# Kernel tuning notes

Measured on AMD Instinct MI355X. Metric: run time of the kernel, lower is better.

The kernel has to match this reference:

```python
"""Hybrid bidirectional encoder layer (Hymba-style parallel head groups).

One combined input projection feeds two token mixers that read the same
pre-RMSNormed input:
  A) differential attention (4 heads, two softmax maps per head, learned lambda)
  B) windowed grouped-query attention (8 q heads / 2 kv heads, +-128 window,
     learned per-head sink logit), evaluated in banded 128-query blocks.
Both mixers use QK RMS-norm and a shared T5 relative-position bias table
(32 bidirectional log-spaced buckets, one column per attention head).
Their outputs are concatenated and sent through one output projection.
The channel mixer is a gated MLP with a centred depthwise conv (width 3)
on the gate branch before SiLU.

Inputs : x_prompt (BATCH, SEQ, D_MODEL), x_sample (DEC_BATCH, DEC_SEQ, D_MODEL)
Outputs: (y_prompt (BATCH, SEQ, D_MODEL), y_sample (DEC_BATCH, DEC_SEQ, D_MODEL))
"""
import math
import jax, jax.numpy as jnp
from jax import lax

D_MODEL = 1024
BATCH = 8
SEQ = 2048
DEPTH = 1
DEC_BATCH = 16
DEC_SEQ = 2048

HEAD_DIM = 64
DIFF_HEADS = 4
WIN_HEADS = 8
WIN_KV_HEADS = 2
WIN_GROUP = WIN_HEADS // WIN_KV_HEADS
WINDOW = 128
BLOCK = 128
N_BUCKETS = 32
MAX_DISTANCE = 128
N_BIAS_HEADS = DIFF_HEADS + WIN_HEADS
D_FF = 2816
CONV_WIDTH = 3
EPS = 1e-6
NEG_INF = -1e30

DIFF_QK_W = DIFF_HEADS * 2 * HEAD_DIM
DIFF_V_W = DIFF_HEADS * 2 * HEAD_DIM
WIN_Q_W = WIN_HEADS * HEAD_DIM
WIN_KV_W = WIN_KV_HEADS * HEAD_DIM
D_IN = 2 * DIFF_QK_W + DIFF_V_W + WIN_Q_W + 2 * WIN_KV_W
D_MIX = DIFF_V_W + WIN_Q_W
SPLIT_POINTS = (DIFF_QK_W, 2 * DIFF_QK_W, 2 * DIFF_QK_W + DIFF_V_W,
                2 * DIFF_QK_W + DIFF_V_W + WIN_Q_W,
                2 * DIFF_QK_W + DIFF_V_W + WIN_Q_W + WIN_KV_W)


def rms_norm(x, g):
    xf = x.astype(jnp.float32)
    y = xf * lax.rsqrt(jnp.mean(xf * xf, axis=-1, keepdims=True) + EPS)
    return (y * g.astype(jnp.float32)).astype(x.dtype)


def rel_bucket(rel):
    """T5 bidirectional relative-position bucket; rel = key_pos - query_pos."""
    nb = N_BUCKETS // 2
    max_exact = nb // 2
    ret = jnp.where(rel > 0, nb, 0)
    n = jnp.abs(rel)
    nf = jnp.maximum(n, 1).astype(jnp.float32)
    large = max_exact + (jnp.log(nf / max_exact) / math.log(MAX_DISTANCE / max_exact)
                         * (nb - max_exact)).astype(jnp.int32)
    large = jnp.minimum(large, nb - 1)
    return ret + jnp.where(n < max_exact, n, large)


def diff_attention(q, k, v, bias_table, lam):
    """q,k: (B,S,H,2,D) normed; v: (B,S,H,2D). Dense bidirectional, swept in query blocks."""
    B, S = q.shape[0], q.shape[1]
    nb = S // BLOCK
    scale = HEAD_DIM ** -0.5
    table = bias_table[:, :DIFF_HEADS]
    kpos = jnp.arange(S)
    qb = q.reshape(B, nb, BLOCK, DIFF_HEADS, 2, HEAD_DIM).transpose(1, 0, 2, 3, 4, 5)
    lam32 = lam.astype(jnp.float32)

    def one_block(args):
        n, qblk = args
        qpos = n * BLOCK + jnp.arange(BLOCK)
        bias = table[rel_bucket(kpos[None, :] - qpos[:, None])]
        s = jnp.einsum('bqhmd,bkhmd->bhmqk', qblk, k).astype(jnp.float32) * scale
        s = s + bias.transpose(2, 0, 1)[None, :, None].astype(jnp.float32)
        p = jax.nn.softmax(s, axis=-1)
        a = p[:, :, 0] - lam32 * p[:, :, 1]
        return jnp.einsum('bhqk,bkhe->bqhe', a.astype(v.dtype), v)

    out = lax.map(one_block, (jnp.arange(nb), qb))
    return out.transpose(1, 0, 2, 3, 4).reshape(B, S, DIFF_HEADS, 2 * HEAD_DIM)


def window_attention(q, k, v, bias_table, sink):
    """q: (B,S,HQ,D); k,v: (B,S,HKV,D). Banded blocks, +-WINDOW, sink logit per head."""
    B, S = q.shape[0], q.shape[1]
    nb = S // BLOCK
    scale = HEAD_DIM ** -0.5
    qb = q.reshape(B, nb, BLOCK, WIN_KV_HEADS, WIN_GROUP, HEAD_DIM)

    def band(t):
        tp = jnp.pad(t, ((0, 0), (BLOCK, BLOCK), (0, 0), (0, 0)))
        tp = tp.reshape(B, nb + 2, BLOCK, WIN_KV_HEADS, HEAD_DIM)
        return jnp.concatenate([tp[:, :-2], tp[:, 1:-1], tp[:, 2:]], axis=2)

    kb, vb = band(k), band(v)
    qi = jnp.arange(BLOCK)
    kj = jnp.arange(3 * BLOCK) - BLOCK
    rel = kj[None, :] - qi[:, None]
    bias = bias_table[rel_bucket(rel)][..., DIFF_HEADS:]
    bias = bias.transpose(2, 0, 1).reshape(WIN_KV_HEADS, WIN_GROUP, BLOCK, 3 * BLOCK)
    kpos = jnp.arange(nb)[:, None] * BLOCK + kj[None, :]
    valid = ((jnp.abs(rel) <= WINDOW)[None]
             & (kpos >= 0)[:, None, :] & (kpos < S)[:, None, :])
    s = jnp.einsum('bnqhgd,bnkhd->bnhgqk', qb, kb).astype(jnp.float32) * scale
    s = s + bias[None, None].astype(jnp.float32)
    s = jnp.where(valid[None, :, None, None], s, NEG_INF)
    sink_col = jnp.broadcast_to(
        sink.astype(jnp.float32).reshape(1, 1, WIN_KV_HEADS, WIN_GROUP, 1, 1),
        s.shape[:-1] + (1,))
    p = jax.nn.softmax(jnp.concatenate([s, sink_col], axis=-1), axis=-1)[..., :-1]
    out = jnp.einsum('bnhgqk,bnkhd->bnqhgd', p.astype(v.dtype), vb)
    return out.reshape(B, S, WIN_HEADS * HEAD_DIM)


def dwconv_centered(u, w, b):
    """Depthwise conv over positions, width CONV_WIDTH, centred, zero padded. u: (B,S,C)."""
    S = u.shape[1]
    pad = CONV_WIDTH // 2
    up = jnp.pad(u, ((0, 0), (pad, pad), (0, 0)))
    return sum(up[:, i:i + S] * w[i] for i in range(CONV_WIDTH)) + b


def encoder_layer(x, layer_idx, norm_attn_g, w_in, diff_q_norm_g, diff_k_norm_g,
                  diff_lambda_q1, diff_lambda_k1, diff_lambda_q2, diff_lambda_k2,
                  diff_subln_g, win_q_norm_g, win_k_norm_g, win_sink, rel_bias,
                  w_out, norm_ffn_g, w_gate, w_up, conv_w, conv_b, w_down):
    B, S = x.shape[0], x.shape[1]
    h = rms_norm(x, norm_attn_g)
    proj = h @ w_in
    dq, dk, dv, wq, wk, wv = jnp.split(proj, SPLIT_POINTS, axis=-1)

    dq = rms_norm(dq.reshape(B, S, DIFF_HEADS, 2, HEAD_DIM), diff_q_norm_g)
    dk = rms_norm(dk.reshape(B, S, DIFF_HEADS, 2, HEAD_DIM), diff_k_norm_g)
    dv = dv.reshape(B, S, DIFF_HEADS, 2 * HEAD_DIM)
    lam_init = 0.8 - 0.6 * math.exp(-0.3 * layer_idx)
    lam = (jnp.exp(jnp.sum(diff_lambda_q1.astype(jnp.float32) * diff_lambda_k1.astype(jnp.float32)))
           - jnp.exp(jnp.sum(diff_lambda_q2.astype(jnp.float32) * diff_lambda_k2.astype(jnp.float32)))
           + lam_init)
    o_a = diff_attention(dq, dk, dv, rel_bias, lam)
    o_a = (rms_norm(o_a, diff_subln_g) * (1.0 - lam_init)).reshape(B, S, DIFF_V_W)

    wq = rms_norm(wq.reshape(B, S, WIN_HEADS, HEAD_DIM), win_q_norm_g)
    wk = rms_norm(wk.reshape(B, S, WIN_KV_HEADS, HEAD_DIM), win_k_norm_g)
    wv = wv.reshape(B, S, WIN_KV_HEADS, HEAD_DIM)
    o_b = window_attention(wq, wk, wv, rel_bias, win_sink)

    x = x + jnp.concatenate([o_a, o_b], axis=-1) @ w_out

    h = rms_norm(x, norm_ffn_g)
    u = dwconv_centered(h @ w_gate, conv_w, conv_b)
    x = x + (jax.nn.silu(u) * (h @ w_up)) @ w_down
    return x


def setup_inputs(seed: int = 0) -> dict:
    key = jax.random.key(seed)
    ks = jax.random.split(key, 22)
    f32 = jnp.float32

    def nrm(k, shape, scale):
        return jax.random.normal(k, shape, f32) * scale

    def gain(k, shape):
        return 1.0 + 0.05 * jax.random.normal(k, shape, f32)

    return {
        'x_prompt': nrm(ks[0], (BATCH, SEQ, D_MODEL), 1.0),
        'x_sample': nrm(ks[1], (DEC_BATCH, DEC_SEQ, D_MODEL), 1.0),
        'norm_attn_g': gain(ks[2], (DEPTH, D_MODEL)),
        'w_in': nrm(ks[3], (DEPTH, D_MODEL, D_IN), D_MODEL ** -0.5),
        'diff_q_norm_g': gain(ks[4], (DEPTH, HEAD_DIM)),
        'diff_k_norm_g': gain(ks[5], (DEPTH, HEAD_DIM)),
        'diff_lambda_q1': nrm(ks[6], (DEPTH, HEAD_DIM), 0.1),
        'diff_lambda_k1': nrm(ks[7], (DEPTH, HEAD_DIM), 0.1),
        'diff_lambda_q2': nrm(ks[8], (DEPTH, HEAD_DIM), 0.1),
        'diff_lambda_k2': nrm(ks[9], (DEPTH, HEAD_DIM), 0.1),
        'diff_subln_g': gain(ks[10], (DEPTH, 2 * HEAD_DIM)),
        'win_q_norm_g': gain(ks[11], (DEPTH, HEAD_DIM)),
        'win_k_norm_g': gain(ks[12], (DEPTH, HEAD_DIM)),
        'win_sink': nrm(ks[13], (DEPTH, WIN_HEADS), 0.5),
        'rel_bias': nrm(ks[14], (N_BUCKETS, N_BIAS_HEADS), 0.5),
        'w_out': nrm(ks[15], (DEPTH, D_MIX, D_MODEL), D_MIX ** -0.5),
        'norm_ffn_g': gain(ks[16], (DEPTH, D_MODEL)),
        'w_gate': nrm(ks[17], (DEPTH, D_MODEL, D_FF), D_MODEL ** -0.5),
        'w_up': nrm(ks[18], (DEPTH, D_MODEL, D_FF), D_MODEL ** -0.5),
        'conv_w': nrm(ks[19], (DEPTH, CONV_WIDTH, D_FF), CONV_WIDTH ** -0.5),
        'conv_b': nrm(ks[20], (DEPTH, D_FF), 0.02),
        'w_down': nrm(ks[21], (DEPTH, D_FF, D_MODEL), D_FF ** -0.5),
    }


def reference(x_prompt, x_sample, norm_attn_g, w_in, diff_q_norm_g, diff_k_norm_g,
              diff_lambda_q1, diff_lambda_k1, diff_lambda_q2, diff_lambda_k2,
              diff_subln_g, win_q_norm_g, win_k_norm_g, win_sink, rel_bias,
              w_out, norm_ffn_g, w_gate, w_up, conv_w, conv_b, w_down):
    def run(x):
        for l in range(DEPTH):
            x = encoder_layer(
                x, l, norm_attn_g[l], w_in[l], diff_q_norm_g[l], diff_k_norm_g[l],
                diff_lambda_q1[l], diff_lambda_k1[l], diff_lambda_q2[l], diff_lambda_k2[l],
                diff_subln_g[l], win_q_norm_g[l], win_k_norm_g[l], win_sink[l], rel_bias,
                w_out[l], norm_ffn_g[l], w_gate[l], w_up[l], conv_w[l], conv_b[l], w_down[l])
        return x

    y_prompt = run(x_prompt)
    y_sample = run(x_sample)
    return (y_prompt, y_sample)
```

## Files before the change

### kernel.hip

```cpp
#include <hip/hip_runtime.h>
#include <hip/hip_bf16.h>
#include <cstdio>
#include <cstdint>

#ifndef MK_N_LAUNCHES
#define MK_N_LAUNCHES 1
#endif

#define LAS __attribute__((address_space(3)))
#define GAS __attribute__((address_space(1)))
typedef unsigned short bf16_t;
typedef short bf16x8 __attribute__((ext_vector_type(8)));
typedef short s16x4 __attribute__((ext_vector_type(4)));
typedef float f32x2 __attribute__((ext_vector_type(2)));
typedef float f32x4 __attribute__((ext_vector_type(4)));
typedef float f32x16 __attribute__((ext_vector_type(16)));
typedef unsigned u32x2 __attribute__((ext_vector_type(2)));
typedef unsigned u32x4 __attribute__((ext_vector_type(4)));
typedef __bf16 bf16x2_t __attribute__((ext_vector_type(2)));

constexpr int DM = 1024, SEQ = 2048, NSEQ = 24, NTOK = NSEQ * SEQ, TOK_P = 8 * SEQ;
constexpr int DIN = 2304, DFF = 2816;
constexpr int C_DQ = 0, C_DK = 512, C_DV = 1024, C_WQ = 1536, C_WK = 2048, C_WV = 2176;
constexpr int NBH = 12;
constexpr float EPS = 1e-6f, LOG2E = 1.4426950408889634f, QSCALE = 0.125f * LOG2E;
constexpr float LAM_INIT = 0.2f;
constexpr int NWAVES = 8;

__device__ __forceinline__ unsigned cvtpk(float lo, float hi) { f32x2 v = {lo, hi}; bf16x2_t b = __builtin_convertvector(v, bf16x2_t); return __builtin_bit_cast(unsigned, b); }
__device__ __forceinline__ u32x4 pack8(f32x4 a, f32x4 b) { u32x4 w; w.x = cvtpk(a[0], a[1]); w.y = cvtpk(a[2], a[3]); w.z = cvtpk(b[0], b[1]); w.w = cvtpk(b[2], b[3]); return w; }
__device__ __forceinline__ float dot4(f32x4 a) { return (a[0] * a[0] + a[1] * a[1]) + (a[2] * a[2] + a[3] * a[3]); }

namespace pg8 {
constexpr int BM = 256, BK = 64, HALF = 128, HTB = HALF * BK * 2, STAGE_BYTES = 8 * HTB, NXCD = 8, WGM = 8;
__host__ __device__ __forceinline__ int lds_byte(int r, int c) { const int st = (r >> 4) * 2 + (c >> 5), rr = r & 15, cc = c & 31, ob = rr * 64 + cc * 2; return st * 1024 + (ob ^ (((ob >> 9) & 1) << 5)); }
__host__ __device__ __forceinline__ void stage_rc(int b, int& R, int& C) { const int st = b / 1024, sb = b % 1024, swz = sb ^ (((sb >> 9) & 1) << 5); R = (st >> 1) * 16 + swz / 64; C = (st & 1) * 32 + (swz % 64) / 2; }
__host__ __device__ __forceinline__ int perm32(int rho) { const int n = rho >> 4, i = rho & 15; return 8 * (i >> 2) + 4 * n + (i & 3); }

typedef int v4i32_t __attribute__((ext_vector_type(4)));
struct Unit { int pm, pn; };
struct Gemm { const bf16_t* A; const bf16_t* Bt; int K; int arows; };

struct StaticOrder {
    int nM, nN, nwg, G, c, rev;
    __device__ void init(int nM_, int nN_, int G_, int c_, int rev_ = 0) { nM = nM_; nN = nN_; nwg = nM * nN; G = G_; c = c_; rev = rev_; }
    __device__ bool next(int i, Unit& u) const {
        const int nr = (nwg - c + G - 1) / G; if (i >= nr) return false;
// ... 42 lines not shown
                v00 = v00 * rn * gv[0][0]; v01 = v01 * rn * gv[0][1]; v10 = v10 * rn * gv[1][0]; v11 = v11 * rn * gv[1][1];
                bf16_t* rowp = base + (size_t)(ai * HALF + m * 16) * DIN;
                const u32x4 pa = pack8(v00, v01), pb = pack8(v10, v11);
                u32x4 px; px.x = (unsigned)__builtin_amdgcn_mov_dpp((int)pb.x, 0x128, 0xf, 0xf, true); px.y = (unsigned)__builtin_amdgcn_mov_dpp((int)pb.y, 0x128, 0xf, 0xf, true);
                px.z = (unsigned)__builtin_amdgcn_mov_dpp((int)pb.z, 0x128, 0xf, 0xf, true); px.w = (unsigned)__builtin_amdgcn_mov_dpp((int)pb.w, 0x128, 0xf, 0xf, true);
                const bool hi8 = (fr & 8) != 0;
                bf16_t* r1p = base + (size_t)(ai * HALF + m * 16 - (hi8 ? 8 : 0)) * DIN + (hi8 ? 32 : 0);
                bf16_t* r2p = base + (size_t)(ai * HALF + m * 16 + (hi8 ? 0 : 8)) * DIN + (hi8 ? 0 : 32);
                *(u32x4*)(r1p) = hi8 ? px : pa; *(u32x4*)(r2p) = hi8 ? pa : px;
            }
    }
};

struct EpiOut {
    static constexpr bool PERM = true;
    const bf16_t* __restrict__ xb; const float* __restrict__ rms; bf16_t* __restrict__ x1b; float* __restrict__ ssq; LAS float* xl;
    __device__ __forceinline__ void pre(const Unit&, int, int) const {}
    __device__ __forceinline__ void operator()(const f32x4 (&acc)[2][2][4][2], const Unit& u, int wr, int wc, int fr, int fq, int lane) const {
        asm volatile("" : "+v"(fr), "+v"(fq));
        const int rowbase = u.pm * BM;
        const int col0 = u.pn * BM + wc * 64 + 8 * fq;
        const bool hi8 = (fr & 8) != 0;
#pragma unroll
        for (int ai = 0; ai < 2; ++ai) {
            u32x4 xv[4][2]; float rr[4];
#pragma unroll
            for (int m = 0; m < 4; ++m) { const size_t row = (size_t)(rowbase + ai * HALF + wr * 64 + m * 16 + fr);
                rr[m] = rms[row];
#pragma unroll
                for (int bj = 0; bj < 2; ++bj) xv[m][bj] = *(const u32x4*)(xb + row * DM + col0 + bj * 32); }
#pragma unroll
            for (int m = 0; m < 4; ++m) {
                const int rl = ai * HALF + wr * 64 + m * 16 + fr; float s = 0.f; u32x4 pk[2];
#pragma unroll
                for (int bj = 0; bj < 2; ++bj) { const u32x4 w = xv[m][bj];
                    f32x4 x0, x1;
                    x0[0] = __uint_as_float(w.x << 16); x0[1] = __uint_as_float(w.x & 0xffff0000u); x0[2] = __uint_as_float(w.y << 16); x0[3] = __uint_as_float(w.y & 0xffff0000u);
                    x1[0] = __uint_as_float(w.z << 16); x1[1] = __uint_as_float(w.z & 0xffff0000u); x1[2] = __uint_as_float(w.w << 16); x1[3] = __uint_as_float(w.w & 0xffff0000u);
                    const f32x4 o0 = x0 * rr[m] + acc[ai][bj][m][0], o1 = x1 * rr[m] + acc[ai][bj][m][1];
                    pk[bj] = pack8(o0, o1);
                    s += dot4(o0) + dot4(o1); }
                u32x4 px; px.x = (unsigned)__builtin_amdgcn_mov_dpp((int)pk[1].x, 0x128, 0xf, 0xf, true); px.y = (unsigned)__builtin_amdgcn_mov_dpp((int)pk[1].y, 0x128, 0xf, 0xf, true);
                px.z = (unsigned)__builtin_amdgcn_mov_dpp((int)pk[1].z, 0x128, 0xf, 0xf, true); px.w = (unsigned)__builtin_amdgcn_mov_dpp((int)pk[1].w, 0x128, 0xf, 0xf, true);
                bf16_t* r1p = x1b + (size_t)(rowbase + rl - (hi8 ? 8 : 0)) * DM + col0 + (hi8 ? 32 : 0);
                bf16_t* r2p = x1b + (size_t)(rowbase + rl + (hi8 ? 0 : 8)) * DM + col0 + (hi8 ? 0 : 32);
                *(u32x4*)(r1p) = hi8 ? px : pk[0]; *(u32x4*)(r2p) = hi8 ? pk[0] : px;
                s += __shfl_xor(s, 16); s += __shfl_xor(s, 32);
                if (fq == 0) xl[rl * 4 + wc] = s;
            }
        }
        asm volatile("s_waitcnt lgkmcnt(0)" ::: "memory"); __builtin_amdgcn_s_barrier(); asm volatile("" ::: "memory");
        const int t = (wr * 4 + wc) * 64 + lane;
        if (t < 256) { const f32x4 q = *(const LAS f32x4*)(xl + t * 4); ssq[(size_t)(rowbase + t) * 4 + u.pn] = (q[0] + q[1]) + (q[2] + q[3]); }
    }
};

__device__ __forceinline__ float dpp8(float x) { return __builtin_bit_cast(float, __builtin_amdgcn_mov_dpp(__builtin_bit_cast(int, x), 0x128, 0xf, 0xf, true)); }
struct EpiDown {
    static constexpr bool PERM = true;
    const bf16_t* __restrict__ x1b; float* __restrict__ out;
    __device__ __forceinline__ void pre(const Unit&, int, int) const {}
    __device__ __forceinline__ void operator()(const f32x4 (&acc)[2][2][4][2], const Unit& u, int wr, int wc, int fr, int fq, int lane) const {
        const int col0 = u.pn * BM + wc * 32 + 8 * fq; const bool hi8 = (fr & 8) != 0;
        u32x4 w[2][4][2];
#pragma unroll
        for (int ai = 0; ai < 2; ++ai)
#pragma unroll
            for (int m = 0; m < 4; ++m) { const size_t off = (size_t)(u.pm * BM + ai * HALF + wr * 64 + m * 16 + fr) * DM + col0;
// ... 576 lines not shown
        for (int i = 0; i < 4; ++i) { const u32x4 v = *(const LAS u32x4*)(sl + i * 512); *(u32x4*)(Ow + (long)i * 8 * DM) = v; }
        asm volatile("s_waitcnt lgkmcnt(0)" ::: "memory");
    }
    asm volatile("s_waitcnt lgkmcnt(0)" ::: "memory"); __syncthreads();
}
#undef SBAR
#undef KSW
}

constexpr size_t MiB = 1u << 20;
constexpr size_t WS_CTL = 0, CTL_ZERO_BYTES = 64 * 1024;
constexpr size_t WS_W1 = 1 * MiB;
constexpr size_t WS_W2 = WS_W1 + (size_t)DIN * DM * 2;
constexpr size_t WS_W3 = WS_W2 + (size_t)DM * DM * 2;
constexpr size_t WS_W4 = WS_W3 + (size_t)2 * DFF * DM * 2;
constexpr size_t WS_SSQ = 24 * MiB;
constexpr size_t WS_XB = 28 * MiB;
constexpr size_t WS_RSTD1 = 27 * MiB;
constexpr size_t WS_FA = 25 * MiB;
constexpr size_t WS_X1Q = WS_XB;
constexpr size_t WS_XQ = 436 * MiB;
constexpr size_t WS_FX = 26 * MiB;
constexpr int CW_WMAX1 = 13824, CW_W1CNT = 16200;
constexpr int CW_WMAX = 8192;
constexpr size_t WS_OB = 340 * MiB;
constexpr size_t WS_PROJ = 124 * MiB;
constexpr size_t WS_X1B = 125 * MiB;
constexpr size_t WS_ACT = 222 * MiB;
constexpr size_t WS_END = WS_ACT + (size_t)NTOK * DFF * 2;
static_assert(WS_OB + (size_t)NTOK * DM * 2 <= WS_XQ && WS_XQ + (size_t)NTOK * DM <= WS_END && WS_PROJ + (size_t)NTOK * DIN * 2 <= WS_XQ, "d_ws map");
static_assert(CW_WMAX + 2 * DFF <= CW_WMAX1 && CW_WMAX1 + DIN <= CW_W1CNT && CW_W1CNT * 4 < CTL_ZERO_BYTES && WS_FA + (size_t)NTOK * 4 <= WS_FX && WS_FX + (size_t)NTOK * 4 <= WS_RSTD1 && WS_SSQ + (size_t)NTOK * 16 <= WS_FA && WS_FA + (size_t)NTOK * 4 <= WS_RSTD1, "d_ws map");
static_assert(WS_W4 + (size_t)DM * DFF * 2 <= WS_SSQ && WS_SSQ + (size_t)NTOK * 64 <= WS_XB && WS_XB + (size_t)NTOK * DM * 2 <= WS_PROJ, "d_ws map");
static_assert(WS_X1B + (size_t)(NTOK + 256) * DM * 2 <= WS_ACT && WS_PROJ + (size_t)NTOK * DIN * 2 <= WS_OB && WS_OB + (size_t)NTOK * DM * 2 <= WS_END && WS_SSQ + (size_t)NTOK * 16 <= WS_RSTD1 && WS_RSTD1 + (size_t)NTOK * 4 <= WS_XB, "d_ws map");
constexpr int CW_BAR = 1024;

constexpr int RING_BYTES = 131072, EPX_OFF = RING_BYTES, LDS_BYTES = 163840, MISC_OFF = LDS_BYTES - 512;
static_assert(att::D_END <= MISC_OFF && att::W_END <= MISC_OFF && EPX_OFF + 22528 <= MISC_OFF, "LDS map");

typedef GAS unsigned gu32;
#define RLX_AGENT __ATOMIC_RELAXED, __HIP_MEMORY_SCOPE_AGENT
#define LDS_WAIT() asm volatile("s_waitcnt lgkmcnt(0)" ::: "memory")

#define XB_TMO      128
#define XB_XCNT(j)  (256  + 64 * (j))
#define XB_XSUB(j)  (1280 + 64 * (j))
#define XB_XGEN(j)  (2304 + 64 * (j))
#define XB_TOP      3328
#define XB_TOPGEN   3392
#define XCD_BAR_WORDS 3456
// ... 73 lines not shown
        u32x4 o; o.x = pk2(s[0 * 33], s[1 * 33]); o.y = pk2(s[2 * 33], s[3 * 33]); o.z = pk2(s[4 * 33], s[5 * 33]); o.w = pk2(s[6 * 33], s[7 * 33]);
        *(u32x4*)(WT + (size_t)(nrow0 + n) * K + k0 + 8 * c) = o; }
    LDS_WAIT(); asm volatile("" ::: "memory");
}

__device__ __forceinline__ void absmax_item(const float* W, int ld, int cbase, int k0, unsigned* wmax, const float* fold, int lane) {
    float wv[32];
#pragma unroll
    for (int i = 0; i < 32; ++i) wv[i] = W[(size_t)(k0 + 2 * i + (lane >> 5)) * ld + cbase + (lane & 31)];
    float m = 0.f;
#pragma unroll
    for (int i = 0; i < 32; ++i) m = __builtin_fmaxf(m, __builtin_fabsf(wv[i] * fold[k0 + 2 * i + (lane >> 5)]));
    m = __builtin_fmaxf(m, __shfl_xor(m, 32));
    if (lane < 32) (void)__hip_atomic_fetch_max(wmax + lane, __float_as_uint(m), __ATOMIC_RELAXED, __HIP_MEMORY_SCOPE_AGENT);
}
__device__ __forceinline__ unsigned q4(float a, float b, float c, float d) {
    const unsigned ua = __float_as_uint(a + 12582912.0f), ub = __float_as_uint(b + 12582912.0f), uc = __float_as_uint(c + 12582912.0f), ud = __float_as_uint(d + 12582912.0f);
    return (ua & 0xffu) | ((ub & 0xffu) << 8) | ((uc & 0xffu) << 16) | (ud << 24);
}
__device__ __forceinline__ void quant_item(const float* W, int ld, int cbase, int K, int k0, signed char* WQ, int nrow0, const float* fold, const unsigned* wmax, LAS float* scr, int lane) {
    float wv[32];
#pragma unroll
    for (int i = 0; i < 32; ++i) wv[i] = W[(size_t)(k0 + 2 * i + (lane >> 5)) * ld + cbase + (lane & 31)];
    const float am = __uint_as_float(__hip_atomic_load(wmax + (lane & 31), __ATOMIC_RELAXED, __HIP_MEMORY_SCOPE_AGENT)); const float inv = am > 0.f ? 127.0f / am : 0.f;
#pragma unroll
    for (int i = 0; i < 32; ++i) { const int kk = 2 * i + (lane >> 5); scr[kk * 33 + (lane & 31)] = wv[i] * fold[k0 + kk] * inv; }
    LDS_WAIT(); asm volatile("" ::: "memory");
    const int n = lane >> 1, c = lane & 1; const LAS float* sp = scr + (32 * c) * 33 + n;
    u32x4 o0, o1;
    o0.x = q4(sp[0 * 33], sp[1 * 33], sp[2 * 33], sp[3 * 33]);     o0.y = q4(sp[4 * 33], sp[5 * 33], sp[6 * 33], sp[7 * 33]);
    o0.z = q4(sp[8 * 33], sp[9 * 33], sp[10 * 33], sp[11 * 33]);   o0.w = q4(sp[12 * 33], sp[13 * 33], sp[14 * 33], sp[15 * 33]);
    o1.x = q4(sp[16 * 33], sp[17 * 33], sp[18 * 33], sp[19 * 33]); o1.y = q4(sp[20 * 33], sp[21 * 33], sp[22 * 33], sp[23 * 33]);
    o1.z = q4(sp[24 * 33], sp[25 * 33], sp[26 * 33], sp[27 * 33]); o1.w = q4(sp[28 * 33], sp[29 * 33], sp[30 * 33], sp[31 * 33]);
    u32x4* dst = (u32x4*)(WQ + (size_t)(nrow0 + n) * K + k0 + 32 * c);
// ... 1 lines not shown
    LDS_WAIT(); asm volatile("" ::: "memory");
}

struct Args { const float* in[22]; float* out; unsigned char* ws; int ph_lo, ph_hi, li, pad; };

__global__ void __launch_bounds__(NWAVES * 64, 2) hymba_fwd(Args args) {
    extern __shared__ __attribute__((aligned(16))) unsigned char lds_raw[];
    LAS unsigned char* lds = (LAS unsigned char*)lds_raw;
    volatile LAS unsigned* MISC = (volatile LAS unsigned*)(lds + MISC_OFF);
    const int tid = threadIdx.x, lane = tid & 63, wave = __builtin_amdgcn_readfirstlane(tid >> 6);
    const int G = gridDim.x; const int bx = blockIdx.x; const int vcu = (G % 8 == 0) ? (bx % 8) * (G / 8) + bx / 8 : bx;
    unsigned char* ws = args.ws;
    unsigned* ctl = (unsigned*)(ws + WS_CTL);
    const float* xp = args.in[0]; const float* xs = args.in[1];
    bf16_t* W1 = (bf16_t*)(ws + WS_W1); bf16_t* W2 = (bf16_t*)(ws + WS_W2); bf16_t* W3 = (bf16_t*)(ws + WS_W3); bf16_t* W4 = (bf16_t*)(ws + WS_W4);
    float* SSQ = (float*)(ws + WS_SSQ); bf16_t* XB = (bf16_t*)(ws + WS_XB); bf16_t* PROJ = (bf16_t*)(ws + WS_PROJ); bf16_t* X1B = (bf16_t*)(ws + WS_X1B); bf16_t* ACT = (bf16_t*)(ws + WS_ACT);
    bf16_t* OB = (bf16_t*)(ws + WS_OB); float* RMS1 = (float*)(ws + WS_RSTD1);
    signed char* XQ = (signed char*)(ws + WS_XQ); float* FX = (float*)(ws + WS_FX); signed char* W1Q = (signed char*)(ws + WS_W1);
    for (int u = tid; u < 128; u += NWAVES * 64) ((LAS unsigned*)(lds + MISC_OFF))[u] = 0u;
    __syncthreads();
    XcdBarrier bar; bar.bar = ctl + CW_BAR + args.li * XCD_BAR_WORDS; bar.x = 0; bar.st = nullptr;
    if (MK_N_LAUNCHES != 6) bar = xcd_barrier_post(ctl + CW_BAR + args.li * XCD_BAR_WORDS, MISC + 8);
    const int lo = args.ph_lo, hi_ph = args.ph_hi;
#ifndef ONLY_PHASE
#define ONLY_PHASE -1
#endif
#define IN(k) ((ONLY_PHASE < 0 || ONLY_PHASE == (k)) && lo <= (k) && (k) < hi_ph)
#define BOTH(k) (IN(k) && IN((k) + 1))
#define GRID_BAR() do { if (MK_N_LAUNCHES != 6) xcd_barrier(bar); } while (0)

    if (IN(0)) {
        LAS float* scr = (LAS float*)(lds + wave * 16384);
        const int gw = vcu * NWAVES + wave, NGW = G * NWAVES;
        constexpr int I1 = (DM / 64) * (DIN / 32), I2 = (DM / 64) * (DM / 32), I3 = (DM / 64) * (2 * DFF / 32), I4 = (DFF / 64) * (DM / 32);
        for (int it = gw; it < I1 + I2 + I3 + I4; it += NGW) {
            int r = it;
            if (r < I1) { const int nblk = DIN / 32, kb = r / nblk, nb = r % nblk, n0 = 32 * nb, pn = n0 >> 8, p = n0 & 255, bj = p >> 7, wc = (p & 127) >> 5;
                absmax_item(args.in[3], DIN, 256 * pn + 64 * wc + 32 * bj, 64 * kb, ctl + CW_WMAX1 + n0, args.in[2], lane);
                __builtin_amdgcn_fence(__ATOMIC_RELEASE, "agent"); if (lane == 0) (void)__hip_atomic_fetch_add(ctl + CW_W1CNT, 1u, __ATOMIC_RELAXED, __HIP_MEMORY_SCOPE_AGENT); continue; } r -= I1;
            if (r < I2) { const int nblk = DM / 32, kb = r / nblk, nb = r % nblk;
                const int n0 = 32 * nb, pn = n0 >> 8, p = n0 & 255, bj = p >> 7, wc = (p & 127) >> 5;
                transpose_item(args.in[15], DM, 256 * pn + 64 * wc + 32 * bj, DM, 64 * kb, W2, n0, args.in[10], 127, 1.0f - LAM_INIT, 512, scr, lane); continue; } r -= I2;
            if (r < I3) { const int nblk = 2 * DFF / 32, kb = r / nblk, nb = r % nblk, n0 = 32 * nb, pn = n0 >> 8, p = n0 & 255, bj = p >> 7, e0 = p & 127;
                absmax_item(bj ? args.in[18] : args.in[17], DFF, 128 * pn + e0, 64 * kb, ctl + CW_WMAX + n0, args.in[16], lane); continue; } r -= I3;
            { const int nblk = DM / 32, kb = r / nblk, nb = r % nblk;
                transpose_item(args.in[21], DM, 32 * nb, DFF, 64 * kb, W4, 32 * nb, nullptr, 0, 1.f, 0, scr, lane); }
        }
        for (int m = gw; m < NTOK; m += 4 * NGW) {
            f32x4 v[4][4]; float ss[4]; int mr[4];
#pragma unroll
            for (int q = 0; q < 4; ++q) { int mm = m + q * NGW; mr[q] = mm; if (mm >= NTOK) mm = m;
                const float* xr = mm < TOK_P ? xp + (size_t)mm * DM : xs + (size_t)(mm - TOK_P) * DM;
#pragma unroll
                for (int j = 0; j < 4; ++j) v[q][j] = __builtin_nontemporal_load((const f32x4*)xr + 64 * j + lane); }
// ... 10 lines not shown
            for (int q = 0; q < 4; ++q) { float a = 0.f;
#pragma unroll
                for (int j = 0; j < 4; ++j) a = __builtin_fmaxf(__builtin_fmaxf(a, __builtin_fmaxf(__builtin_fabsf(v[q][j][0]), __builtin_fabsf(v[q][j][1]))), __builtin_fmaxf(__builtin_fabsf(v[q][j][2]), __builtin_fabsf(v[q][j][3])));
                am[q] = a; }
#pragma unroll
            for (int o = 1; o < 64; o <<= 1) {
#pragma unroll
                for (int q = 0; q < 4; ++q) am[q] = __builtin_fmaxf(am[q], __shfl_xor(am[q], o)); }
#pragma unroll
            for (int q = 0; q < 4; ++q) if (mr[q] < NTOK) { const float ms = ss[q] * (1.f / DM) + EPS; const float r = __builtin_amdgcn_rsqf(ms);
                { const float inv = am[q] > 0.f ? 127.0f / am[q] : 0.f;
                  unsigned* oq = (unsigned*)(XQ + (size_t)mr[q] * DM) + lane;
#pragma unroll
                  for (int j = 0; j < 4; ++j) oq[64 * j] = q4(v[q][j][0] * inv, v[q][j][1] * inv, v[q][j][2] * inv, v[q][j][3] * inv);
                  if (lane == 0) FX[mr[q]] = am[q] * r * (1.0f / 127.0f); }
                if (lane == 0) RMS1[mr[q]] = ms * r;
                u32x2* o8 = (u32x2*)(XB + (size_t)mr[q] * DM) + lane;
#pragma unroll
                for (int j = 0; j < 4; ++j) { u32x2 w; w.x = cvtpk(v[q][j][0] * r, v[q][j][1] * r); w.y = cvtpk(v[q][j][2] * r, v[q][j][3] * r); o8[64 * j] = w; } }
        }
        { unsigned sp = 0; while (__builtin_amdgcn_readfirstlane(__hip_atomic_load(ctl + CW_W1CNT, __ATOMIC_RELAXED, __HIP_MEMORY_SCOPE_AGENT)) < (unsigned)I1) { __builtin_amdgcn_s_sleep(2); if (++sp > (1u << 22)) break; }
          __builtin_amdgcn_fence(__ATOMIC_ACQUIRE, "agent"); }
        for (int r = gw; r < I1; r += NGW) { const int nblk = DIN / 32, kb = r / nblk, nb = r % nblk, n0 = 32 * nb, pn = n0 >> 8, p = n0 & 255, bj = p >> 7, wc = (p & 127) >> 5;
            quant_item(args.in[3], DIN, 256 * pn + 64 * wc + 32 * bj, DM, 64 * kb, W1Q, n0, args.in[2], ctl + CW_WMAX1 + n0, scr, lane); }
        if (BOTH(0)) GRID_BAR();
    }

    if (IN(1)) {
        pg8::Gemm g{(const bf16_t*)XQ, (const bf16_t*)W1Q, DM / 2, 256}; pg8::StaticOrder S; S.init(NTOK / 256, DIN / 256, G, bx);
        { LAS float* gl = (LAS float*)(lds + EPX_OFF);
          if (tid < 256) { const int v = tid >> 6, d = tid & 63; gl[tid] = (v == 0 ? args.in[4] : v == 1 ? args.in[5] : v == 2 ? args.in[11] : args.in[12])[d]; }
          LDS_WAIT(); __syncthreads(); }
        pg8::EpiProj E{PROJ, (const LAS float*)(lds + EPX_OFF), FX, (const float*)(ctl + CW_WMAX1)};
        pg8::gemm_phase<pg8::EpiProj, pg8::StaticOrder, true, true, true>(lds, g, S, E);
// ... 10 lines not shown
        const float lam = ((const LAS float*)(lds + MISC_OFF))[16];
        const int per = (768 + G - 1) / G;
#ifndef NO_DIFF
        for (int i = 0; i < per; ++i) { const int u = vcu * per + i; if (u < 768) { const int bh = u >> 3, qb = u & 7;
            att::diff_unit(bh >> 2, bh & 3, qb, PROJ, OB, (LAS char*)lds, lam, args.in[14]); } }
#endif
#ifndef NO_WIN
        for (int i = 0; i < per; ++i) { const int u = vcu * per + i; if (u < 768) { const int bk = u >> 4, qb = u & 15;
            att::win_unit(bk >> 1, bk & 1, qb, PROJ, OB, (LAS char*)lds, args.in[14], args.in[13]); } }
#endif
        if (BOTH(2)) GRID_BAR();
    }

    if (IN(3)) {
        pg8::Gemm g{OB, W2, DM, 256}; pg8::StaticOrder S; S.init(NTOK / 256, DM / 256, G, bx);
        pg8::EpiOut E{XB, RMS1, X1B, SSQ, (LAS float*)(lds + EPX_OFF)};
        pg8::gemm_phase<pg8::EpiOut, pg8::StaticOrder>(lds, g, S, E);
        if (BOTH(3)) GRID_BAR();
    }

    if (IN(4)) {
        signed char* W3Q = (signed char*)(ws + WS_W3); signed char* X1Q = (signed char*)(ws + WS_X1Q); float* FA = (float*)(ws + WS_FA);
        {
            LAS float* scr = (LAS float*)(lds + wave * 16384);
            const int gw = vcu * NWAVES + wave, NGW = G * NWAVES;
            constexpr int I3 = (DM / 64) * (2 * DFF / 32);
            for (int r = gw; r < I3; r += NGW) { const int nblk = 2 * DFF / 32, kb = r / nblk, nb = r % nblk, n0 = 32 * nb, pn = n0 >> 8, p = n0 & 255, bj = p >> 7, e0 = p & 127;
                quant_item(bj ? args.in[18] : args.in[17], DFF, 128 * pn + e0, DM, 64 * kb, W3Q, n0, args.in[16], ctl + CW_WMAX + n0, scr, lane); }
            for (int m = gw; m < NTOK; m += 4 * NGW) {
                u32x4 va[4], vb[4]; int mr[4];
#pragma unroll
                for (int q = 0; q < 4; ++q) { int mm = m + q * NGW; mr[q] = mm; if (mm >= NTOK) mm = m;
                    const u32x4* xr = (const u32x4*)(X1B + (size_t)mm * DM) + 2 * lane; va[q] = xr[0]; vb[q] = xr[1]; }
#pragma unroll
                for (int q = 0; q < 4; ++q) {
                    const unsigned w[8] = {va[q].x, va[q].y, va[q].z, va[q].w, vb[q].x, vb[q].y, vb[q].z, vb[q].w};
                    float f[16]; float am = 0.f;
#pragma unroll
                    for (int j = 0; j < 8; ++j) { f[2 * j] = __uint_as_float(w[j] << 16); f[2 * j + 1] = __uint_as_float(w[j] & 0xffff0000u); am = __builtin_fmaxf(am, __builtin_fmaxf(__builtin_fabsf(f[2 * j]), __builtin_fabsf(f[2 * j + 1]))); }
#pragma unroll
                    for (int o = 1; o < 64; o <<= 1) am = __builtin_fmaxf(am, __shfl_xor(am, o));
                    if (mr[q] < NTOK) { const float inv = am > 0.f ? 127.0f / am : 0.f;
                        u32x4 o; o.x = q4(f[0] * inv, f[1] * inv, f[2] * inv, f[3] * inv); o.y = q4(f[4] * inv, f[5] * inv, f[6] * inv, f[7] * inv);
                        o.z = q4(f[8] * inv, f[9] * inv, f[10] * inv, f[11] * inv); o.w = q4(f[12] * inv, f[13] * inv, f[14] * inv, f[15] * inv);
                        ((u32x4*)(X1Q + (size_t)mr[q] * DM))[lane] = o;
                        if (lane == 0) { const f32x4 qs = *(const f32x4*)(SSQ + (size_t)mr[q] * 4); const float ssum = (qs[0] + qs[1]) + (qs[2] + qs[3]);
                            FA[mr[q]] = __builtin_amdgcn_rsqf(ssum * (1.0f / DM) + EPS) * am * (1.0f / 127.0f); } }
                }
            }
        }
        GRID_BAR();
        pg8::Gemm g{(const bf16_t*)(X1Q - DM), (const bf16_t*)W3Q, DM / 2, 254}; pg8::StaticOrder S; S.init(194, 2 * DFF / 256, G, bx);
        pg8::EpiFfn E{ACT, FA, (const float*)(ctl + CW_WMAX), args.in[19], args.in[20], (LAS float*)(lds + EPX_OFF)};
        pg8::gemm_phase<pg8::EpiFfn, pg8::StaticOrder, true, true, true>(lds, g, S, E);
        if (BOTH(4)) GRID_BAR();
    }

    if (IN(5)) {
        pg8::Gemm g{ACT, W4, DFF, 256}; pg8::StaticOrder S; S.init(NTOK / 256, DM / 256, G, bx, 1);
        pg8::EpiDown E{X1B, args.out};
        pg8::gemm_phase<pg8::EpiDown, pg8::StaticOrder>(lds, g, S, E);
    }
#undef IN
#undef BOTH
#undef GRID_BAR
}
// ... 34 lines not shown
```

Baseline: 1.346 ms.

## Fuse FFN-input int8 quantization into out-projection epilogue with per-row-block counters

The out-projection GEMM epilogue now reads the fp32 residual input directly instead of a precomputed bf16 normalized copy, computes the row sum-of-squares and absmax, and exchanges them across the four column tiles through global slots plus a per-row-block atomic counter. It then quantizes the residual output to int8 and writes the FFN scale factors. This removes the separate quantization pass, one grid barrier, and the bf16 XB/RMS1 writes in the earlier stage. The cost is a spin-wait inside the GEMM epilogue that depends on all four column tiles of a row block being co-resident. The workspace layout is also reshuffled, and one release fence is replaced by a vmcnt wait.

```diff
diff --git a/kernel.hip b/kernel.hip
--- a/kernel.hip
+++ b/kernel.hip
@@ -31,6 +31,10 @@
 __device__ __forceinline__ u32x4 pack8(f32x4 a, f32x4 b) { u32x4 w; w.x = cvtpk(a[0], a[1]); w.y = cvtpk(a[2], a[3]); w.z = cvtpk(b[0], b[1]); w.w = cvtpk(b[2], b[3]); return w; }
 __device__ __forceinline__ float dot4(f32x4 a) { return (a[0] * a[0] + a[1] * a[1]) + (a[2] * a[2] + a[3] * a[3]); }
 
+__device__ __forceinline__ unsigned q4(float a, float b, float c, float d) {
+    const unsigned ua = __float_as_uint(a + 12582912.0f), ub = __float_as_uint(b + 12582912.0f), uc = __float_as_uint(c + 12582912.0f), ud = __float_as_uint(d + 12582912.0f);
+    return (ua & 0xffu) | ((ub & 0xffu) << 8) | ((uc & 0xffu) << 16) | (ud << 24);
+}
 namespace pg8 {
 constexpr int BM = 256, BK = 64, HALF = 128, HTB = HALF * BK * 2, STAGE_BYTES = 8 * HTB, NXCD = 8, WGM = 8;
 __host__ __device__ __forceinline__ int lds_byte(int r, int c) { const int st = (r >> 4) * 2 + (c >> 5), rr = r & 15, cc = c & 31, ob = rr * 64 + cc * 2; return st * 1024 + (ob ^ (((ob >> 9) & 1) << 5)); }
@@ -103,31 +107,35 @@
 
 struct EpiOut {
     static constexpr bool PERM = true;
-    const bf16_t* __restrict__ xb; const float* __restrict__ rms; bf16_t* __restrict__ x1b; float* __restrict__ ssq; LAS float* xl;
+    const float* __restrict__ xp; const float* __restrict__ xsm; bf16_t* __restrict__ x1b; LAS float* xl;
+    signed char* x1q; float* fa; float* xs; unsigned* cnt;
     __device__ __forceinline__ void pre(const Unit&, int, int) const {}
-    __device__ __forceinline__ void operator()(const f32x4 (&acc)[2][2][4][2], const Unit& u, int wr, int wc, int fr, int fq, int lane) const {
+    __device__ __forceinline__ void operator()(f32x4 (&acc)[2][2][4][2], const Unit& u, int wr, int wc, int fr, int fq, int lane) const {
         asm volatile("" : "+v"(fr), "+v"(fq));
         const int rowbase = u.pm * BM;
         const int col0 = u.pn * BM + wc * 64 + 8 * fq;
         const bool hi8 = (fr & 8) != 0;
+        const float* xrow0 = rowbase < TOK_P ? xp + (size_t)rowbase * DM : xsm + (size_t)(rowbase - TOK_P) * DM;
 #pragma unroll
         for (int ai = 0; ai < 2; ++ai) {
-            u32x4 xv[4][2]; float rr[4];
-#pragma unroll
-            for (int m = 0; m < 4; ++m) { const size_t row = (size_t)(rowbase + ai * HALF + wr * 64 + m * 16 + fr);
-                rr[m] = rms[row];
-#pragma unroll
-                for (int bj = 0; bj < 2; ++bj) xv[m][bj] = *(const u32x4*)(xb + row * DM + col0 + bj * 32); }
+            f32x4 xv[4][2][2];
+#pragma unroll
+            for (int m = 0; m < 4; ++m) { const float* xr = xrow0 + (size_t)(ai * HALF + wr * 64 + m * 16 + fr) * DM + col0;
+#pragma unroll
+                for (int bj = 0; bj < 2; ++bj) { xv[m][bj][0] = *(const f32x4*)(xr + bj * 32); xv[m][bj][1] = *(const f32x4*)(xr + bj * 32 + 4); } }
 #pragma unroll
             for (int m = 0; m < 4; ++m) {
-                const int rl = ai * HALF + wr * 64 + m * 16 + fr; float s = 0.f; u32x4 pk[2];
-#pragma unroll
-                for (int bj = 0; bj < 2; ++bj) { const u32x4 w = xv[m][bj];
-                    f32x4 x0, x1;
-                    x0[0] = __uint_as_float(w.x << 16); x0[1] = __uint_as_float(w.x & 0xffff0000u); x0[2] = __uint_as_float(w.y << 16); x0[3] = __uint_as_float(w.y & 0xffff0000u);
-                    x1[0] = __uint_as_float(w.z << 16); x1[1] = __uint_as_float(w.z & 0xffff0000u); x1[2] = __uint_as_float(w.w << 16); x1[3] = __uint_as_float(w.w & 0xffff0000u);
-                    const f32x4 o0 = x0 * rr[m] + acc[ai][bj][m][0], o1 = x1 * rr[m] + acc[ai][bj][m][1];
+                const int rl = ai * HALF + wr * 64 + m * 16 + fr; float s = 0.f, am = 0.f; u32x4 pk[2];
+#pragma unroll
+                for (int bj = 0; bj < 2; ++bj) {
+                    const f32x4 o0 = xv[m][bj][0] + acc[ai][bj][m][0], o1 = xv[m][bj][1] + acc[ai][bj][m][1];
                     pk[bj] = pack8(o0, o1);
+                    f32x4 b0, b1;
+                    b0[0] = __uint_as_float(pk[bj].x << 16); b0[1] = __uint_as_float(pk[bj].x & 0xffff0000u); b0[2] = __uint_as_float(pk[bj].y << 16); b0[3] = __uint_as_float(pk[bj].y & 0xffff0000u);
+                    b1[0] = __uint_as_float(pk[bj].z << 16); b1[1] = __uint_as_float(pk[bj].z & 0xffff0000u); b1[2] = __uint_as_float(pk[bj].w << 16); b1[3] = __uint_as_float(pk[bj].w & 0xffff0000u);
+                    acc[ai][bj][m][0] = b0; acc[ai][bj][m][1] = b1;
+#pragma unroll
+                    for (int i = 0; i < 4; ++i) am = __builtin_fmaxf(am, __builtin_fmaxf(__builtin_fabsf(b0[i]), __builtin_fabsf(b1[i])));
                     s += dot4(o0) + dot4(o1); }
                 u32x4 px; px.x = (unsigned)__builtin_amdgcn_mov_dpp((int)pk[1].x, 0x128, 0xf, 0xf, true); px.y = (unsigned)__builtin_amdgcn_mov_dpp((int)pk[1].y, 0x128, 0xf, 0xf, true);
                 px.z = (unsigned)__builtin_amdgcn_mov_dpp((int)pk[1].z, 0x128, 0xf, 0xf, true); px.w = (unsigned)__builtin_amdgcn_mov_dpp((int)pk[1].w, 0x128, 0xf, 0xf, true);
@@ -135,12 +143,41 @@
                 bf16_t* r2p = x1b + (size_t)(rowbase + rl + (hi8 ? 0 : 8)) * DM + col0 + (hi8 ? 0 : 32);
                 *(u32x4*)(r1p) = hi8 ? px : pk[0]; *(u32x4*)(r2p) = hi8 ? pk[0] : px;
                 s += __shfl_xor(s, 16); s += __shfl_xor(s, 32);
-                if (fq == 0) xl[rl * 4 + wc] = s;
+                am = __builtin_fmaxf(am, __shfl_xor(am, 16)); am = __builtin_fmaxf(am, __shfl_xor(am, 32));
+                if (fq == 0) { xl[rl * 8 + wc] = s; xl[rl * 8 + 4 + wc] = am; }
             }
         }
         asm volatile("s_waitcnt lgkmcnt(0)" ::: "memory"); __builtin_amdgcn_s_barrier(); asm volatile("" ::: "memory");
         const int t = (wr * 4 + wc) * 64 + lane;
-        if (t < 256) { const f32x4 q = *(const LAS f32x4*)(xl + t * 4); ssq[(size_t)(rowbase + t) * 4 + u.pn] = (q[0] + q[1]) + (q[2] + q[3]); }
+        if (t < 256) {
+            const f32x4 q = *(const LAS f32x4*)(xl + t * 8), a4 = *(const LAS f32x4*)(xl + t * 8 + 4);
+            float* sl = xs + ((size_t)(rowbase + t) * 4 + u.pn) * 2;
+            __hip_atomic_store(sl, (q[0] + q[1]) + (q[2] + q[3]), __ATOMIC_RELAXED, __HIP_MEMORY_SCOPE_AGENT);
+            __hip_atomic_store(sl + 1, __builtin_fmaxf(__builtin_fmaxf(a4[0], a4[1]), __builtin_fmaxf(a4[2], a4[3])), __ATOMIC_RELAXED, __HIP_MEMORY_SCOPE_AGENT);
+            asm volatile("s_waitcnt vmcnt(0)" ::: "memory");
+            if (lane == 0) (void)__hip_atomic_fetch_add(cnt + u.pm, 1u, __ATOMIC_RELAXED, __HIP_MEMORY_SCOPE_AGENT);
+        }
+        if (t < 64) {
+            unsigned sp = 0; while (__builtin_amdgcn_readfirstlane(__hip_atomic_load(cnt + u.pm, __ATOMIC_RELAXED, __HIP_MEMORY_SCOPE_AGENT)) < 16u) { __builtin_amdgcn_s_sleep(1); if (++sp > (1u << 22)) break; }
+        }
+        asm volatile("s_waitcnt lgkmcnt(0)" ::: "memory"); __builtin_amdgcn_s_barrier(); asm volatile("" ::: "memory");
+        if (t < 256) {
+            const float* sl = xs + (size_t)(rowbase + t) * 8; float ss = 0.f, am = 0.f;
+#pragma unroll
+            for (int j = 0; j < 4; ++j) { ss += __hip_atomic_load(sl + 2 * j, __ATOMIC_RELAXED, __HIP_MEMORY_SCOPE_AGENT); am = __builtin_fmaxf(am, __hip_atomic_load(sl + 2 * j + 1, __ATOMIC_RELAXED, __HIP_MEMORY_SCOPE_AGENT)); }
+            xl[2048 + t] = am > 0.f ? 127.0f / am : 0.f;
+            if (u.pn == 0) fa[rowbase + t] = __builtin_amdgcn_rsqf(ss * (1.0f / DM) + EPS) * am * (1.0f / 127.0f);
+        }
+        asm volatile("s_waitcnt lgkmcnt(0)" ::: "memory"); __builtin_amdgcn_s_barrier(); asm volatile("" ::: "memory");
+#pragma unroll
+        for (int ai = 0; ai < 2; ++ai)
+#pragma unroll
+            for (int m = 0; m < 4; ++m) { const int rl = ai * HALF + wr * 64 + m * 16 + fr; const float inv = xl[2048 + rl];
+                signed char* qp = x1q + (size_t)(rowbase + rl) * DM + col0;
+#pragma unroll
+                for (int bj = 0; bj < 2; ++bj) { const f32x4 b0 = acc[ai][bj][m][0] * inv, b1 = acc[ai][bj][m][1] * inv;
+                    u32x2 o; o.x = q4(b0[0], b0[1], b0[2], b0[3]); o.y = q4(b1[0], b1[1], b1[2], b1[3]);
+                    *(u32x2*)(qp + 32 * bj) = o; } }
     }
 };
 
@@ -747,25 +784,23 @@
 constexpr size_t WS_W2 = WS_W1 + (size_t)DIN * DM * 2;
 constexpr size_t WS_W3 = WS_W2 + (size_t)DM * DM * 2;
 constexpr size_t WS_W4 = WS_W3 + (size_t)2 * DFF * DM * 2;
-constexpr size_t WS_SSQ = 24 * MiB;
-constexpr size_t WS_XB = 28 * MiB;
-constexpr size_t WS_RSTD1 = 27 * MiB;
-constexpr size_t WS_FA = 25 * MiB;
-constexpr size_t WS_X1Q = WS_XB;
-constexpr size_t WS_XQ = 436 * MiB;
-constexpr size_t WS_FX = 26 * MiB;
+constexpr size_t WS_XS = 24 * MiB;
+constexpr int CW_P3CNT = 4480;
+constexpr size_t WS_FA = 26 * MiB;
+constexpr size_t WS_FX = 26 * MiB + 512 * 1024;
 constexpr int CW_WMAX1 = 13824, CW_W1CNT = 16200;
 constexpr int CW_WMAX = 8192;
-constexpr size_t WS_OB = 340 * MiB;
-constexpr size_t WS_PROJ = 124 * MiB;
-constexpr size_t WS_X1B = 125 * MiB;
-constexpr size_t WS_ACT = 222 * MiB;
-constexpr size_t WS_END = WS_ACT + (size_t)NTOK * DFF * 2;
-static_assert(WS_OB + (size_t)NTOK * DM * 2 <= WS_XQ && WS_XQ + (size_t)NTOK * DM <= WS_END && WS_PROJ + (size_t)NTOK * DIN * 2 <= WS_XQ, "d_ws map");
-static_assert(CW_WMAX + 2 * DFF <= CW_WMAX1 && CW_WMAX1 + DIN <= CW_W1CNT && CW_W1CNT * 4 < CTL_ZERO_BYTES && WS_FA + (size_t)NTOK * 4 <= WS_FX && WS_FX + (size_t)NTOK * 4 <= WS_RSTD1 && WS_SSQ + (size_t)NTOK * 16 <= WS_FA && WS_FA + (size_t)NTOK * 4 <= WS_RSTD1, "d_ws map");
-static_assert(WS_W4 + (size_t)DM * DFF * 2 <= WS_SSQ && WS_SSQ + (size_t)NTOK * 64 <= WS_XB && WS_XB + (size_t)NTOK * DM * 2 <= WS_PROJ, "d_ws map");
-static_assert(WS_X1B + (size_t)(NTOK + 256) * DM * 2 <= WS_ACT && WS_PROJ + (size_t)NTOK * DIN * 2 <= WS_OB && WS_OB + (size_t)NTOK * DM * 2 <= WS_END && WS_SSQ + (size_t)NTOK * 16 <= WS_RSTD1 && WS_RSTD1 + (size_t)NTOK * 4 <= WS_XB, "d_ws map");
-constexpr int CW_BAR = 1024;
+constexpr size_t WS_PROJ = 28 * MiB;
+constexpr size_t WS_OB = 244 * MiB;
+constexpr size_t WS_XQ = 340 * MiB;
+constexpr size_t WS_X1Q = 340 * MiB;
+constexpr size_t WS_X1B = 388 * MiB;
+constexpr size_t WS_ACT = 28 * MiB;
+constexpr size_t WS_END = WS_X1B + (size_t)NTOK * DM * 2;
+static_assert(WS_W4 + (size_t)DM * DFF * 2 <= WS_XS && WS_XS + (size_t)NTOK * 32 <= WS_FA && WS_FA + (size_t)NTOK * 4 <= WS_FX && WS_FX + (size_t)NTOK * 4 <= WS_PROJ, "d_ws map");
+static_assert(WS_PROJ + (size_t)NTOK * DIN * 2 <= WS_OB && WS_OB + (size_t)NTOK * DM * 2 <= WS_XQ && WS_XQ + (size_t)NTOK * DM <= WS_X1B && WS_ACT + (size_t)NTOK * DFF * 2 <= WS_X1Q - 4096, "d_ws map");
+static_assert(CW_WMAX + 2 * DFF <= CW_WMAX1 && CW_WMAX1 + DIN <= CW_W1CNT && CW_W1CNT * 4 < CTL_ZERO_BYTES && 1024 + 3456 <= CW_P3CNT && CW_P3CNT + 192 <= CW_WMAX, "d_ws map");
+constexpr int CW_BAR = 1024, XCD_BAR_WORDS_C = 3456;
 
 constexpr int RING_BYTES = 131072, EPX_OFF = RING_BYTES, LDS_BYTES = 163840, MISC_OFF = LDS_BYTES - 512;
 static_assert(att::D_END <= MISC_OFF && att::W_END <= MISC_OFF && EPX_OFF + 22528 <= MISC_OFF, "LDS map");
@@ -869,10 +904,6 @@
     m = __builtin_fmaxf(m, __shfl_xor(m, 32));
     if (lane < 32) (void)__hip_atomic_fetch_max(wmax + lane, __float_as_uint(m), __ATOMIC_RELAXED, __HIP_MEMORY_SCOPE_AGENT);
 }
-__device__ __forceinline__ unsigned q4(float a, float b, float c, float d) {
-    const unsigned ua = __float_as_uint(a + 12582912.0f), ub = __float_as_uint(b + 12582912.0f), uc = __float_as_uint(c + 12582912.0f), ud = __float_as_uint(d + 12582912.0f);
-    return (ua & 0xffu) | ((ub & 0xffu) << 8) | ((uc & 0xffu) << 16) | (ud << 24);
-}
 __device__ __forceinline__ void quant_item(const float* W, int ld, int cbase, int K, int k0, signed char* WQ, int nrow0, const float* fold, const unsigned* wmax, LAS float* scr, int lane) {
     float wv[32];
 #pragma unroll
@@ -904,8 +935,8 @@
     unsigned* ctl = (unsigned*)(ws + WS_CTL);
     const float* xp = args.in[0]; const float* xs = args.in[1];
     bf16_t* W1 = (bf16_t*)(ws + WS_W1); bf16_t* W2 = (bf16_t*)(ws + WS_W2); bf16_t* W3 = (bf16_t*)(ws + WS_W3); bf16_t* W4 = (bf16_t*)(ws + WS_W4);
-    float* SSQ = (float*)(ws + WS_SSQ); bf16_t* XB = (bf16_t*)(ws + WS_XB); bf16_t* PROJ = (bf16_t*)(ws + WS_PROJ); bf16_t* X1B = (bf16_t*)(ws + WS_X1B); bf16_t* ACT = (bf16_t*)(ws + WS_ACT);
-    bf16_t* OB = (bf16_t*)(ws + WS_OB); float* RMS1 = (float*)(ws + WS_RSTD1);
+    bf16_t* PROJ = (bf16_t*)(ws + WS_PROJ); bf16_t* X1B = (bf16_t*)(ws + WS_X1B); bf16_t* ACT = (bf16_t*)(ws + WS_ACT);
+    bf16_t* OB = (bf16_t*)(ws + WS_OB);
     signed char* XQ = (signed char*)(ws + WS_XQ); float* FX = (float*)(ws + WS_FX); signed char* W1Q = (signed char*)(ws + WS_W1);
     for (int u = tid; u < 128; u += NWAVES * 64) ((LAS unsigned*)(lds + MISC_OFF))[u] = 0u;
     __syncthreads();
@@ -927,7 +958,7 @@
             int r = it;
             if (r < I1) { const int nblk = DIN / 32, kb = r / nblk, nb = r % nblk, n0 = 32 * nb, pn = n0 >> 8, p = n0 & 255, bj = p >> 7, wc = (p & 127) >> 5;
                 absmax_item(args.in[3], DIN, 256 * pn + 64 * wc + 32 * bj, 64 * kb, ctl + CW_WMAX1 + n0, args.in[2], lane);
-                __builtin_amdgcn_fence(__ATOMIC_RELEASE, "agent"); if (lane == 0) (void)__hip_atomic_fetch_add(ctl + CW_W1CNT, 1u, __ATOMIC_RELAXED, __HIP_MEMORY_SCOPE_AGENT); continue; } r -= I1;
+                asm volatile("s_waitcnt vmcnt(0)" ::: "memory"); if (lane == 0) (void)__hip_atomic_fetch_add(ctl + CW_W1CNT, 1u, __ATOMIC_RELAXED, __HIP_MEMORY_SCOPE_AGENT); continue; } r -= I1;
             if (r < I2) { const int nblk = DM / 32, kb = r / nblk, nb = r % nblk;
                 const int n0 = 32 * nb, pn = n0 >> 8, p = n0 & 255, bj = p >> 7, wc = (p & 127) >> 5;
                 transpose_item(args.in[15], DM, 256 * pn + 64 * wc + 32 * bj, DM, 64 * kb, W2, n0, args.in[10], 127, 1.0f - LAM_INIT, 512, scr, lane); continue; } r -= I2;
@@ -968,10 +999,7 @@
 #pragma unroll
                   for (int j = 0; j < 4; ++j) oq[64 * j] = q4(v[q][j][0] * inv, v[q][j][1] * inv, v[q][j][2] * inv, v[q][j][3] * inv);
                   if (lane == 0) FX[mr[q]] = am[q] * r * (1.0f / 127.0f); }
-                if (lane == 0) RMS1[mr[q]] = ms * r;
-                u32x2* o8 = (u32x2*)(XB + (size_t)mr[q] * DM) + lane;
-#pragma unroll
-                for (int j = 0; j < 4; ++j) { u32x2 w; w.x = cvtpk(v[q][j][0] * r, v[q][j][1] * r); w.y = cvtpk(v[q][j][2] * r, v[q][j][3] * r); o8[64 * j] = w; } }
+            }
         }
         { unsigned sp = 0; while (__builtin_amdgcn_readfirstlane(__hip_atomic_load(ctl + CW_W1CNT, __ATOMIC_RELAXED, __HIP_MEMORY_SCOPE_AGENT)) < (unsigned)I1) { __builtin_amdgcn_s_sleep(2); if (++sp > (1u << 22)) break; }
           __builtin_amdgcn_fence(__ATOMIC_ACQUIRE, "agent"); }
@@ -1012,42 +1040,21 @@
 
     if (IN(3)) {
         pg8::Gemm g{OB, W2, DM, 256}; pg8::StaticOrder S; S.init(NTOK / 256, DM / 256, G, bx);
-        pg8::EpiOut E{XB, RMS1, X1B, SSQ, (LAS float*)(lds + EPX_OFF)};
-        pg8::gemm_phase<pg8::EpiOut, pg8::StaticOrder>(lds, g, S, E);
-        if (BOTH(3)) GRID_BAR();
-    }
-
-    if (IN(4)) {
-        signed char* W3Q = (signed char*)(ws + WS_W3); signed char* X1Q = (signed char*)(ws + WS_X1Q); float* FA = (float*)(ws + WS_FA);
         {
             LAS float* scr = (LAS float*)(lds + wave * 16384);
             const int gw = vcu * NWAVES + wave, NGW = G * NWAVES;
             constexpr int I3 = (DM / 64) * (2 * DFF / 32);
             for (int r = gw; r < I3; r += NGW) { const int nblk = 2 * DFF / 32, kb = r / nblk, nb = r % nblk, n0 = 32 * nb, pn = n0 >> 8, p = n0 & 255, bj = p >> 7, e0 = p & 127;
-                quant_item(bj ? args.in[18] : args.in[17], DFF, 128 * pn + e0, DM, 64 * kb, W3Q, n0, args.in[16], ctl + CW_WMAX + n0, scr, lane); }
-            for (int m = gw; m < NTOK; m += 4 * NGW) {
-                u32x4 va[4], vb[4]; int mr[4];
-#pragma unroll
-                for (int q = 0; q < 4; ++q) { int mm = m + q * NGW; mr[q] = mm; if (mm >= NTOK) mm = m;
-                    const u32x4* xr = (const u32x4*)(X1B + (size_t)mm * DM) + 2 * lane; va[q] = xr[0]; vb[q] = xr[1]; }
-#pragma unroll
-                for (int q = 0; q < 4; ++q) {
-                    const unsigned w[8] = {va[q].x, va[q].y, va[q].z, va[q].w, vb[q].x, vb[q].y, vb[q].z, vb[q].w};
-                    float f[16]; float am = 0.f;
-#pragma unroll
-                    for (int j = 0; j < 8; ++j) { f[2 * j] = __uint_as_float(w[j] << 16); f[2 * j + 1] = __uint_as_float(w[j] & 0xffff0000u); am = __builtin_fmaxf(am, __builtin_fmaxf(__builtin_fabsf(f[2 * j]), __builtin_fabsf(f[2 * j + 1]))); }
-#pragma unroll
-                    for (int o = 1; o < 64; o <<= 1) am = __builtin_fmaxf(am, __shfl_xor(am, o));
-                    if (mr[q] < NTOK) { const float inv = am > 0.f ? 127.0f / am : 0.f;
-                        u32x4 o; o.x = q4(f[0] * inv, f[1] * inv, f[2] * inv, f[3] * inv); o.y = q4(f[4] * inv, f[5] * inv, f[6] * inv, f[7] * inv);
-                        o.z = q4(f[8] * inv, f[9] * inv, f[10] * inv, f[11] * inv); o.w = q4(f[12] * inv, f[13] * inv, f[14] * inv, f[15] * inv);
-                        ((u32x4*)(X1Q + (size_t)mr[q] * DM))[lane] = o;
-                        if (lane == 0) { const f32x4 qs = *(const f32x4*)(SSQ + (size_t)mr[q] * 4); const float ssum = (qs[0] + qs[1]) + (qs[2] + qs[3]);
-                            FA[mr[q]] = __builtin_amdgcn_rsqf(ssum * (1.0f / DM) + EPS) * am * (1.0f / 127.0f); } }
-                }
-            }
+                quant_item(bj ? args.in[18] : args.in[17], DFF, 128 * pn + e0, DM, 64 * kb, (signed char*)(ws + WS_W3), n0, args.in[16], ctl + CW_WMAX + n0, scr, lane); }
+            __syncthreads();
         }
-        GRID_BAR();
+        pg8::EpiOut E{xp, xs, X1B, (LAS float*)(lds + EPX_OFF), (signed char*)(ws + WS_X1Q), (float*)(ws + WS_FA), (float*)(ws + WS_XS), ctl + CW_P3CNT};
+        pg8::gemm_phase<pg8::EpiOut, pg8::StaticOrder>(lds, g, S, E);
+        if (BOTH(3)) GRID_BAR();
+    }
+
+    if (IN(4)) {
+        signed char* W3Q = (signed char*)(ws + WS_W3); signed char* X1Q = (signed char*)(ws + WS_X1Q); float* FA = (float*)(ws + WS_FA);
         pg8::Gemm g{(const bf16_t*)(X1Q - DM), (const bf16_t*)W3Q, DM / 2, 254}; pg8::StaticOrder S; S.init(194, 2 * DFF / 256, G, bx);
         pg8::EpiFfn E{ACT, FA, (const float*)(ctl + CW_WMAX), args.in[19], args.in[20], (LAS float*)(lds + EPX_OFF)};
         pg8::gemm_phase<pg8::EpiFfn, pg8::StaticOrder, true, true, true>(lds, g, S, E);
```

New measurement: 1.339 ms. About the same (-0.5%).
